# Optimization experiments

Hardware: AMD Instinct MI355X
Metric: run time of the kernel (lower is better)

## Reference

```python
import jax
import jax.numpy as jnp
from jax import lax

D_MODEL = 1024
BATCH = 32
SEQ = 2048
DEC_BATCH = 32
DEC_SEQ = 32
PAST_LEN = 4096

CHUNK = 64
N_META = 16
Q_BLOCK = 128
EPS = 1e-6
NEG = -1e30
MLA_HEADS = 8
QK_NOPE = 64
QK_ROPE = 32
V_DIM = 64
Q_LORA = 256
KV_LORA = 128
ROPE_BASE = 10000.0
ATTN_SCALE = (QK_NOPE + QK_ROPE) ** -0.5
MLA_DIM = MLA_HEADS * V_DIM
MLA_COLS = Q_LORA + KV_LORA + QK_ROPE
RWKV_HEADS = 8
RWKV_HEAD = 64
RWKV_DIM = RWKV_HEADS * RWKV_HEAD
DECAY_LORA = 64
AAA_LORA = 64
GATE_LORA = 128
LNX_EPS = 64e-5
RWKV_COLS = 3 * RWKV_DIM + DECAY_LORA + AAA_LORA + GATE_LORA
IN_COLS = MLA_COLS + RWKV_COLS
MIX_DIM = MLA_DIM + RWKV_DIM
D_FF = -(-8 * D_MODEL // (3 * 256)) * 256


def rmsnorm(x, g, eps=EPS):
    xf = x.astype(jnp.float32)
    y = xf * lax.rsqrt(jnp.mean(xf * xf, axis=-1, keepdims=True) + eps)
    return (y * g.astype(jnp.float32)).astype(x.dtype)


def rope(x, pos):
    half = x.shape[-1] // 2
    inv = ROPE_BASE ** (-jnp.arange(half, dtype=jnp.float32) / half)
    ang = pos.astype(jnp.float32)[:, None] * inv[None, :]
    shape = (ang.shape[0],) + (1,) * (x.ndim - 3) + (half,)
    cos = jnp.cos(ang).reshape(shape).astype(x.dtype)
    sin = jnp.sin(ang).reshape(shape).astype(x.dtype)
    x1, x2 = x[..., :half], x[..., half:]
    return jnp.concatenate([x1 * cos - x2 * sin, x1 * sin + x2 * cos], axis=-1)


def mla_kv_rows(p_mla, pos, kv_norm_g, kn_rope_g):
    c = rmsnorm(p_mla[..., Q_LORA:Q_LORA + KV_LORA], kv_norm_g)
    kr = rope(rmsnorm(p_mla[..., Q_LORA + KV_LORA:MLA_COLS], kn_rope_g), pos)
    return c, kr


def mla_queries(p_mla, pos, q_norm_g, w_q_up, qn_nope_g, qn_rope_g):
    b, l = p_mla.shape[:2]
    ql = rmsnorm(p_mla[..., :Q_LORA], q_norm_g)
    q = (ql @ w_q_up).reshape(b, l, MLA_HEADS, QK_NOPE + QK_ROPE)
    qn = rmsnorm(q[..., :QK_NOPE], qn_nope_g)
    qr = rope(rmsnorm(q[..., QK_NOPE:], qn_rope_g), pos)
    return qn, qr


def expand_latent(c, w_kv_up, kn_nope_g):
    b, l = c.shape[:2]
    kv = (c @ w_kv_up).reshape(b, l, MLA_HEADS, QK_NOPE + V_DIM)
    return rmsnorm(kv[..., :QK_NOPE], kn_nope_g), kv[..., QK_NOPE:]


def attend_block(qn, qr, q_chunk, kn, kr, v, k_chunk):
    s = jnp.einsum('bqhd,bkhd->bhqk', qn, kn) + jnp.einsum('bqhr,bkr->bhqk', qr, kr)
    s = s.astype(jnp.float32) * ATTN_SCALE
    mask = k_chunk[None, :] <= q_chunk[:, None]
    s = jnp.where(mask[None, None], s, NEG)
    p = jax.nn.softmax(s, axis=-1).astype(v.dtype)
    return jnp.einsum('bhqk,bkhd->bqhd', p, v)


def prompt_attention(qn, qr, q_chunk, kn, kr, v, k_chunk):
    b, s = qn.shape[:2]
    nb = s // Q_BLOCK

    def blocks(t):
        return jnp.swapaxes(t.reshape((b, nb, Q_BLOCK) + t.shape[2:]), 0, 1)

    out = lax.map(lambda a: attend_block(a[0], a[1], a[2], kn, kr, v, k_chunk),
                  (blocks(qn), blocks(qr), q_chunk.reshape(nb, Q_BLOCK)))
    return jnp.swapaxes(out, 0, 1).reshape(b, s, MLA_DIM)


def heads(t):
    return t.reshape(t.shape[:-1] + (RWKV_HEADS, RWKV_HEAD))


def rwkv_inputs(p_rw, prev, mu_shift, w0, w2, a0, a2, k_k, k_a):
    shifted = jnp.concatenate([prev[:, None, :].astype(p_rw.dtype), p_rw[:, :-1]], axis=1)
    xm = p_rw + (shifted - p_rw) * mu_shift
    o = RWKV_DIM
    r, k, v = xm[..., :o], xm[..., o:2 * o], xm[..., 2 * o:3 * o]
    wl = xm[..., 3 * o:3 * o + DECAY_LORA]
    al = xm[..., 3 * o + DECAY_LORA:3 * o + DECAY_LORA + AAA_LORA]
    gl = xm[..., 3 * o + DECAY_LORA + AAA_LORA:]
    w_log = -jax.nn.softplus(-(w0 + jnp.tanh(wl) @ w2).astype(jnp.float32)) - 0.5
    decay = jnp.exp(-jnp.exp(w_log))
    a = jax.nn.sigmoid((a0 + al @ a2).astype(jnp.float32))
    kk = heads((k * k_k).astype(jnp.float32))
    kk = kk / jnp.maximum(jnp.sqrt(jnp.sum(kk * kk, axis=-1, keepdims=True)), 1e-12)
    k_eff = k.astype(jnp.float32) * (1.0 + (a - 1.0) * k_a.astype(jnp.float32))
    return (heads(r.astype(jnp.float32)), heads(decay), heads(k_eff),
            heads(v.astype(jnp.float32)), kk, heads(a), gl)


def wkv_scan(s0, r, w, k, v, kk, a):
    def step(S, inp):
        r_t, w_t, k_t, v_t, kk_t, a_t = inp
        sa = jnp.einsum('bhvk,bhk->bhv', S, -kk_t)
        S = (S * w_t[:, :, None, :] + sa[..., None] * (kk_t * a_t)[:, :, None, :]
             + v_t[..., None] * k_t[:, :, None, :])
        return S, jnp.einsum('bhvk,bhk->bhv', S, r_t)

    xs = tuple(jnp.swapaxes(t, 0, 1) for t in (r, w, k, v, kk, a))
    S, ys = lax.scan(step, s0.astype(jnp.float32), xs)
    return S, jnp.swapaxes(ys, 0, 1)


def rwkv_out(y, r, k, v, gl, g2, r_k, lnx_g, lnx_b):
    b, l = y.shape[:2]
    mean = jnp.mean(y, axis=-1, keepdims=True)
    var = jnp.mean(jnp.square(y - mean), axis=-1, keepdims=True)
    yn = ((y - mean) * lax.rsqrt(var + LNX_EPS)).reshape(b, l, RWKV_DIM)
    yn = yn * lnx_g.astype(jnp.float32) + lnx_b.astype(jnp.float32)
    bonus = (jnp.sum(r * k * r_k.astype(jnp.float32), axis=-1, keepdims=True) * v).reshape(b, l, RWKV_DIM)
    g = jax.nn.sigmoid(gl) @ g2
    return (yn + bonus).astype(gl.dtype) * g


def layer_tail(x, attn, rw, attn_out_g, w_out, norm_ffn_g, w_gate, w_up, w_down):
    mix = jnp.concatenate([rmsnorm(attn, attn_out_g), rw], axis=-1)
    h = x + mix @ w_out
    u = rmsnorm(h, norm_ffn_g)
    return h + (jax.nn.silu(u @ w_gate) * (u @ w_up)) @ w_down


def setup_inputs(seed: int = 0) -> dict:
    key = jax.random.key(seed)
    ks = jax.random.split(key, 40)

    def nrm(k, shape, scale):
        return jax.random.normal(k, shape, jnp.float32) * scale

    return {
        'x_prompt': nrm(ks[0], (BATCH, SEQ, D_MODEL), 1.0),
        'x_sample': nrm(ks[1], (DEC_BATCH, DEC_SEQ, D_MODEL), 1.0),
        'cache_kv_latent': nrm(ks[2], (DEC_BATCH, PAST_LEN, KV_LORA), 1.0),
        'cache_k_rope': nrm(ks[3], (DEC_BATCH, PAST_LEN, QK_ROPE), 1.0),
        'state_wkv': nrm(ks[4], (DEC_BATCH, RWKV_HEADS, RWKV_HEAD, RWKV_HEAD), 0.1),
        'state_shift': nrm(ks[5], (DEC_BATCH, RWKV_COLS), 1.0),
        'meta_tokens': nrm(ks[6], (N_META, D_MODEL), 1.0),
        'norm_mix_g': 1.0 + nrm(ks[7], (D_MODEL,), 0.02),
        'w_in': nrm(ks[8], (D_MODEL, IN_COLS), D_MODEL ** -0.5),
        'q_norm_g': 1.0 + nrm(ks[9], (Q_LORA,), 0.02),
        'w_q_up': nrm(ks[10], (Q_LORA, MLA_HEADS * (QK_NOPE + QK_ROPE)), Q_LORA ** -0.5),
        'kv_norm_g': 1.0 + nrm(ks[11], (KV_LORA,), 0.02),
        'w_kv_up': nrm(ks[12], (KV_LORA, MLA_HEADS * (QK_NOPE + V_DIM)), KV_LORA ** -0.5),
        'qn_nope_g': 1.0 + nrm(ks[13], (QK_NOPE,), 0.02),
        'qn_rope_g': 1.0 + nrm(ks[14], (QK_ROPE,), 0.02),
        'kn_nope_g': 1.0 + nrm(ks[15], (QK_NOPE,), 0.02),
        'kn_rope_g': 1.0 + nrm(ks[16], (QK_ROPE,), 0.02),
        'attn_out_g': 1.0 + nrm(ks[17], (MLA_DIM,), 0.02),
        'mu_shift': jax.random.uniform(ks[18], (RWKV_COLS,), jnp.float32, 0.0, 1.0),
        'w0': jax.random.uniform(ks[19], (RWKV_DIM,), jnp.float32, -6.0, -1.0),
        'w2': nrm(ks[20], (DECAY_LORA, RWKV_DIM), 0.1 * DECAY_LORA ** -0.5),
        'a0': nrm(ks[21], (RWKV_DIM,), 0.1),
        'a2': nrm(ks[22], (AAA_LORA, RWKV_DIM), 0.5 * AAA_LORA ** -0.5),
        'g2': nrm(ks[23], (GATE_LORA, RWKV_DIM), GATE_LORA ** -0.5),
        'k_k': 0.85 + nrm(ks[24], (RWKV_DIM,), 0.02),
        'k_a': 1.0 + nrm(ks[25], (RWKV_DIM,), 0.02),
        'r_k': nrm(ks[26], (RWKV_HEADS, RWKV_HEAD), 0.1),
        'lnx_g': 1.0 + nrm(ks[27], (RWKV_DIM,), 0.02),
        'lnx_b': nrm(ks[28], (RWKV_DIM,), 0.02),
        'w_out': nrm(ks[29], (MIX_DIM, D_MODEL), MIX_DIM ** -0.5),
        'norm_ffn_g': 1.0 + nrm(ks[30], (D_MODEL,), 0.02),
        'w_gate': nrm(ks[31], (D_MODEL, D_FF), D_MODEL ** -0.5),
        'w_up': nrm(ks[32], (D_MODEL, D_FF), D_MODEL ** -0.5),
        'w_down': nrm(ks[33], (D_FF, D_MODEL), D_FF ** -0.5),
    }


def reference(x_prompt, x_sample, cache_kv_latent, cache_k_rope, state_wkv, state_shift,
              meta_tokens, norm_mix_g, w_in, q_norm_g, w_q_up, kv_norm_g, w_kv_up,
              qn_nope_g, qn_rope_g, kn_nope_g, kn_rope_g, attn_out_g, mu_shift, w0, w2,
              a0, a2, g2, k_k, k_a, r_k, lnx_g, lnx_b, w_out, norm_ffn_g, w_gate, w_up, w_down):
    b, s = x_prompt.shape[:2]
    L = N_META + s
    xf = jnp.concatenate([jnp.broadcast_to(meta_tokens.astype(x_prompt.dtype)[None], (b, N_META, D_MODEL)),
                          x_prompt], axis=1)
    proj = rmsnorm(xf, norm_mix_g) @ w_in
    p_mla, p_rw = proj[..., :MLA_COLS], proj[..., MLA_COLS:]
    pos = jnp.arange(L, dtype=jnp.int32)
    k_chunk = jnp.concatenate([jnp.full((N_META,), -1, jnp.int32),
                               jnp.arange(s, dtype=jnp.int32) // CHUNK])
    q_chunk = jnp.arange(s, dtype=jnp.int32) // CHUNK
    c_p, kr_p = mla_kv_rows(p_mla, pos, kv_norm_g, kn_rope_g)
    kn_p, v_p = expand_latent(c_p, w_kv_up, kn_nope_g)
    qn_p, qr_p = mla_queries(p_mla[:, N_META:], pos[N_META:], q_norm_g, w_q_up, qn_nope_g, qn_rope_g)
    attn_p = prompt_attention(qn_p, qr_p, q_chunk, kn_p, kr_p, v_p, k_chunk)
    r, w, k, v, kk, a, gl = rwkv_inputs(p_rw, jnp.zeros((b, RWKV_COLS), p_rw.dtype),
                                        mu_shift, w0, w2, a0, a2, k_k, k_a)
    wkv_p, y_rw = wkv_scan(jnp.zeros((b, RWKV_HEADS, RWKV_HEAD, RWKV_HEAD), jnp.float32),
                           r, w, k, v, kk, a)
    rw_p = rwkv_out(y_rw[:, N_META:], r[:, N_META:], k[:, N_META:], v[:, N_META:],
                    gl[:, N_META:], g2, r_k, lnx_g, lnx_b)
    y_prompt = layer_tail(x_prompt, attn_p, rw_p, attn_out_g, w_out, norm_ffn_g, w_gate, w_up, w_down)
    shift_p = p_rw[:, -1]

    db, ds = x_sample.shape[:2]
    past = cache_kv_latent.shape[1]
    proj_s = rmsnorm(x_sample, norm_mix_g) @ w_in
    ps_mla, ps_rw = proj_s[..., :MLA_COLS], proj_s[..., MLA_COLS:]
    pos_s = past + jnp.arange(ds, dtype=jnp.int32)
    c_s, kr_s = mla_kv_rows(ps_mla, pos_s, kv_norm_g, kn_rope_g)
# ... rest of the reference not shown
```

## Files before the change

### kernel.hip

```cpp
#include <hip/hip_runtime.h>
#include <hip/hip_cooperative_groups.h>
#include <cstdio>
#include <cstdint>
namespace cg = cooperative_groups;

namespace pg8 {
#define PG8_LAS __attribute__((address_space(3)))
typedef unsigned short bf16_t;
typedef short bf16x8 __attribute__((ext_vector_type(8)));
typedef float f32x4 __attribute__((ext_vector_type(4)));
typedef unsigned u32x4 __attribute__((ext_vector_type(4)));
constexpr int BM = 256, BK = 64, HALF = 128, HTB = HALF * BK * 2  , STAGE_BYTES = 8 * HTB, NXCD = 8, WGM = 8;

__host__ __device__ __forceinline__ int lds_byte(int r, int c) { const int st = (r >> 4) * 2 + (c >> 5), rr = r & 15, cc = c & 31, ob = rr * 64 + cc * 2; return st * 1024 + (ob ^ (((ob >> 9) & 1) << 5)); }
__host__ __device__ __forceinline__ void stage_rc(int b, int& R, int& C) { const int st = b / 1024, sb = b % 1024, swz = sb ^ (((sb >> 9) & 1) << 5); R = (st >> 1) * 16 + swz / 64; C = (st & 1) * 32 + (swz % 64) / 2; }
__host__ __device__ __forceinline__ int perm32(int rho) { const int n = rho >> 4, i = rho & 15; return 8 * (i >> 2) + 4 * n + (i & 3); }

struct Unit { int pm, pn, kc; };
struct Gemm { const bf16_t* A; const bf16_t* Bt; int M, N, K, Kc, wv; };

struct StaticOrder {
    int nM, nN, nwg, G, c;
    __host__ __device__ void init(int M, int N, int G_, int c_) { nM = M / BM; nN = N / BM; nwg = nM * nN; G = G_; c = c_; }
    __host__ __device__ bool next(int i, Unit& u) const {
// ... 350 lines not shown
    }
};
}

__device__ __forceinline__ float wsrc(const P& p, int mat, int n, int k) {
    switch (mat) {
    case 0: return n < INCOLS ? p.w_in[(size_t)k * INCOLS + n] : 0.f;
    case 1: return p.w_qup[(size_t)k * 768 + n];
    case 2: { const int pn = n >> 8, bj = (n >> 7) & 1, wc = (n >> 5) & 3, x = n & 31, slot = pn * 4 + wc;
              const int c = (slot & 7) * 128 + (slot < 8 ? 0 : 64) + 32 * bj + x;
              return p.w_kvup[(size_t)k * 1024 + c]; }
    case 3: { if (n < 512) return k < 64 ? p.w2[(size_t)k * 512 + n] : 0.f;
              if (n < 1024) return (k >= 64 && k < 128) ? p.a2[(size_t)(k - 64) * 512 + (n - 512)] : 0.f;
              return k >= 128 ? p.g2[(size_t)(k - 128) * 512 + (n - 1024)] : 0.f; }
    case 4: return p.w_out[(size_t)k * 1024 + n];
    case 5: { const int pn = n >> 8, r = n & 255; return r < 128 ? p.w_gate[(size_t)k * DFF + pn * 128 + r] : p.w_up[(size_t)k * DFF + pn * 128 + r - 128]; }
    default: return p.w_down[(size_t)k * 1024 + n];
    }
}
__device__ __forceinline__ const float* xn_src(const P& p, int row) {
    if (row < MP) { const int b = row / LP, t = row % LP; return t < NMETA ? p.meta + (size_t)t * DM : p.xp + ((size_t)b * SEQ + (t - NMETA)) * DM; }
    return p.xs + (size_t)(row - MP) * DM;
}
__device__ __forceinline__ void phase_e0(const P& p, int wv, LAS unsigned char* lds) {
    LAS float* T = (LAS float*)lds;
    const int tid_l = wv * 64 + lane_id(); const int tid = tid_l, lane = tid & 63, wave = tid >> 6;
    constexpr int NT = 3120;
#define E0_DECODE(T_, mat, K, n0, k0, dst) do { int r_; \
        if ((T_) < 576)       { mat = 0; r_ = (T_);        K = 1024; dst = (bf16_t*)(p.ws + WS_WIN); } \
        else if ((T_) < 624)  { mat = 1; r_ = (T_) - 576;  K = 256;  dst = (bf16_t*)(p.ws + WS_WQ); } \
        else if ((T_) < 656)  { mat = 2; r_ = (T_) - 624;  K = 128;  dst = (bf16_t*)(p.ws + WS_WKV); } \
        else if ((T_) < 752)  { mat = 3; r_ = (T_) - 656;  K = 256;  dst = (bf16_t*)(p.ws + WS_WL); } \
        else if ((T_) < 1008) { mat = 4; r_ = (T_) - 752;  K = 1024; dst = (bf16_t*)(p.ws + WS_WOUT); } \
        else if ((T_) < 2416) { mat = 5; r_ = (T_) - 1008; K = 1024; dst = (bf16_t*)(p.ws + WS_WGU); } \
        else                  { mat = 6; r_ = (T_) - 2416; K = 2816; dst = (bf16_t*)(p.ws + WS_WDN); } \
        const int nkt_ = K / 64; n0 = (r_ / nkt_) * 64; k0 = (r_ % nkt_) * 64; } while (0)
    {
        float v[8];
        int t = blockIdx.x;
        if (t < NT) { int mat, K, n0, k0; bf16_t* dst; E0_DECODE(t, mat, K, n0, k0, dst); (void)dst;
#pragma unroll
            for (int i = 0; i < 8; ++i) v[i] = wsrc(p, mat, n0 + (tid & 63), k0 + (tid >> 6) + 8 * i); }
        for (; t < NT; t += gridDim.x) {
            int mat, K, n0, k0; bf16_t* dst; E0_DECODE(t, mat, K, n0, k0, dst); (void)mat;
#pragma unroll
            for (int i = 0; i < 8; ++i) T[((tid >> 6) + 8 * i) * 65 + (tid & 63)] = v[i];
            __syncthreads();
            const int tn = t + gridDim.x;
            if (tn < NT) { int mat2, K2, n02, k02; bf16_t* dst2; E0_DECODE(tn, mat2, K2, n02, k02, dst2); (void)dst2;
#pragma unroll
                for (int i = 0; i < 8; ++i) v[i] = wsrc(p, mat2, n02 + (tid & 63), k02 + (tid >> 6) + 8 * i); }
#pragma unroll
            for (int i = 0; i < 4; ++i) { const int n = (tid >> 5) + 16 * i, kq = tid & 31;
                *(unsigned*)(dst + (size_t)(n0 + n) * K + k0 + 2 * kq) = pk2(T[(2 * kq) * 65 + n], T[(2 * kq + 1) * 65 + n]); }
            __syncthreads();
        }
    }
#undef E0_DECODE
    bf16_t* XN = (bf16_t*)(p.ws + WS_XN);
    f32x4 g[4];
#pragma unroll
    for (int j = 0; j < 4; ++j) g[j] = *(const f32x4*)(p.g_mix + 4 * lane + 256 * j);
    const int xstride = gridDim.x * 8;
    for (int row = blockIdx.x * 8 + wave; row < M1; row += 2 * xstride) {
        const int rowb = row + xstride; const bool hb = rowb < M1;
        const float* sa = xn_src(p, row); const float* sb = xn_src(p, hb ? rowb : row);
        f32x4 va[4], vb[4]; float ssa = 0.f, ssb = 0.f;
#pragma unroll
        for (int j = 0; j < 4; ++j) { va[j] = *(const f32x4*)(sa + 4 * lane + 256 * j); vb[j] = *(const f32x4*)(sb + 4 * lane + 256 * j); }
#pragma unroll
        for (int j = 0; j < 4; ++j) { ssa += (va[j][0] * va[j][0] + va[j][1] * va[j][1]) + (va[j][2] * va[j][2] + va[j][3] * va[j][3]);
                                      ssb += (vb[j][0] * vb[j][0] + vb[j][1] * vb[j][1]) + (vb[j][2] * vb[j][2] + vb[j][3] * vb[j][3]); }
        const float rsa = rsqrtf(wave_sum(ssa) * (1.0f / DM) + EPS), rsb = rsqrtf(wave_sum(ssb) * (1.0f / DM) + EPS);
#pragma unroll
        for (int j = 0; j < 4; ++j) { const f32x4 o = va[j] * g[j] * rsa; u32x2 w; w.x = pk2(o[0], o[1]); w.y = pk2(o[2], o[3]);
            *(u32x2*)(XN + (size_t)row * DM + 4 * lane + 256 * j) = w; }
        if (hb) {
#pragma unroll
            for (int j = 0; j < 4; ++j) { const f32x4 o = vb[j] * g[j] * rsb; u32x2 w; w.x = pk2(o[0], o[1]); w.y = pk2(o[2], o[3]);
                *(u32x2*)(XN + (size_t)rowb * DM + 4 * lane + 256 * j) = w; } }
    }
}

struct E1Raw { u32x2 q; unsigned c, kr; u32x2 cur[7], prv[7]; };
__device__ __forceinline__ void e1_load(E1Raw& R, const bf16_t* PROJ, int row, int lane) {
    const bf16_t* pr = PROJ + (size_t)row * NPROJ;
    R.q = *(const u32x2*)(pr + 4 * lane); R.c = *(const unsigned*)(pr + 256 + 2 * lane); R.kr = pr[384 + (lane & 31)];
#pragma unroll
    for (int idx = 0; idx < 7; ++idx) R.cur[idx] = *(const u32x2*)(pr + RW0 + 4 * lane + 256 * idx);
    const bool nofirst = row < MP ? (row % LP != 0) : (((row - MP) & 31) != 0);
#pragma unroll
    for (int idx = 0; idx < 7; ++idx) R.prv[idx] = nofirst ? *(const u32x2*)(pr - NPROJ + RW0 + 4 * lane + 256 * idx) : (u32x2){0u, 0u};
}
__device__ __forceinline__ void e1_finish(const P& p, const E1Raw& R, int row, int lane, f32x4 gq, f32x2 gkv, float gkr) {
    bf16_t* QL = (bf16_t*)(p.ws + WS_QL); bf16_t* CALL = (bf16_t*)(p.ws + WS_CALL); bf16_t* KRALL = (bf16_t*)(p.ws + WS_KRALL);
    bf16_t* RKV = (bf16_t*)(p.ws + WS_RKV); bf16_t* LIN = (bf16_t*)(p.ws + WS_LIN);
    const bool isP = row < MP;
        int b, t; if (isP) { b = row / LP; t = row % LP; } else { b = (row - MP) >> 5; t = (row - MP) & 31; }
        const int rowk = isP ? b * KPB + 48 + t : MKP + b * KSAMP + PAST + t;
        const float pos = isP ? (float)t : (float)(PAST + t);
        { const u32x2 raw = R.q; const float x0 = bflo(raw.x), x1 = bfhi(raw.x), x2 = bflo(raw.y), x3 = bfhi(raw.y);
          const float rs = rsqrtf(wave_sum((x0 * x0 + x1 * x1) + (x2 * x2 + x3 * x3)) * (1.0f / 256.0f) + EPS);
          u32x2 w; w.x = pk2(x0 * rs * gq[0], x1 * rs * gq[1]); w.y = pk2(x2 * rs * gq[2], x3 * rs * gq[3]);
          *(u32x2*)(QL + (size_t)row * 256 + 4 * lane) = w; }
        { const unsigned raw = R.c; const float x0 = bflo(raw), x1 = bfhi(raw);
          const float rs = rsqrtf(wave_sum(x0 * x0 + x1 * x1) * (1.0f / 128.0f) + EPS);
          const float c0 = x0 * rs * gkv[0], c1 = x1 * rs * gkv[1];
          float* dst = isP ? p.out + OFF_KVP + ((size_t)b * LP + t) * 128 : p.out + OFF_KVS + ((size_t)b * DSQ + t) * 128;
          *(f32x2*)(dst + 2 * lane) = (f32x2){c0, c1};
          *(unsigned*)(CALL + (size_t)rowk * 128 + 2 * lane) = pk2(c0, c1); }
        { const int j = lane & 31; const float x = bf2f(R.kr);
          float ss = x * x; ss += __shfl_xor(ss, 1); ss += __shfl_xor(ss, 2); ss += __shfl_xor(ss, 4); ss += __shfl_xor(ss, 8); ss += __shfl_xor(ss, 16);
          const float y = x * rsqrtf(ss * (1.0f / 32.0f) + EPS) * gkr;
          const float pa = __shfl_xor(y, 16);
          float c, s; rope_cs(pos, j & 15, c, s);
          const float o = j < 16 ? y * c - pa * s : pa * s + y * c;
          if (lane < 32) {
              float* dst = isP ? p.out + OFF_KRP + ((size_t)b * LP + t) * 32 : p.out + OFF_KRS + ((size_t)b * DSQ + t) * 32;
              dst[j] = o; KRALL[(size_t)rowk * 32 + j] = (bf16_t)(pk2(o, 0.f) & 0xffffu);
          } }
        const bool first = (t == 0), last = isP ? (t == LP - 1) : (t == DSQ - 1);
        float* shdst = isP ? p.out + OFF_SHP + (size_t)b * RWC : p.out + OFF_SHS + (size_t)b * RWC;
#pragma unroll
        for (int idx = 0; idx < 7; ++idx) {
            const int c = 4 * lane + 256 * idx;
            const u32x2 raw = R.cur[idx];
            const f32x4 cur = {bflo(raw.x), bfhi(raw.x), bflo(raw.y), bfhi(raw.y)};
            f32x4 prev;
            if (first) { if (isP) prev = (f32x4){0.f, 0.f, 0.f, 0.f}; else prev = *(const f32x4*)(p.sshift + (size_t)b * RWC + c); }
            else { const u32x2 rp = R.prv[idx]; prev = (f32x4){bflo(rp.x), bfhi(rp.x), bflo(rp.y), bfhi(rp.y)}; }
            const f32x4 mu = *(const f32x4*)(p.mu + c);
            f32x4 xm = cur + (prev - cur) * mu;
            if (last) *(f32x4*)(shdst + c) = cur;
            if (idx < 6) { u32x2 w; w.x = pk2(xm[0], xm[1]); w.y = pk2(xm[2], xm[3]); *(u32x2*)(RKV + (size_t)row * 1536 + c) = w; }
            else {
                const int lc = 4 * lane;
                if (lc < 64) {
#pragma unroll
                    for (int e = 0; e < 4; ++e) xm[e] = tanhf(xm[e]); }
                else if (lc >= 128) {
#pragma unroll
                    for (int e = 0; e < 4; ++e) xm[e] = sigmoidf_(xm[e]); }
                u32x2 w; w.x = pk2(xm[0], xm[1]); w.y = pk2(xm[2], xm[3]); *(u32x2*)(LIN + (size_t)row * 256 + lc) = w;
            }
        }
    }
__device__ __forceinline__ void phase_e1(const P& p, int wv) {
    const int tid_l = wv * 64 + lane_id(); const int tid = tid_l, lane = tid & 63, wave = tid >> 6;
    const bf16_t* PROJ = (const bf16_t*)(p.ws + WS_PROJ);
    bf16_t* QL = (bf16_t*)(p.ws + WS_QL); bf16_t* CALL = (bf16_t*)(p.ws + WS_CALL); bf16_t* KRALL = (bf16_t*)(p.ws + WS_KRALL);
    bf16_t* RKV = (bf16_t*)(p.ws + WS_RKV); bf16_t* LIN = (bf16_t*)(p.ws + WS_LIN);
    {
        const size_t gt = (size_t)blockIdx.x * 512 + tid, gs = (size_t)gridDim.x * 512;
        {
            constexpr size_t NV1 = (size_t)NB * PAST * 128 / 4, NV2 = (size_t)NB * PAST * 32 / 4;
            for (size_t e = gt; e < NV1; e += 4 * gs) {
                f32x4 v[4];
#pragma unroll
                for (int u = 0; u < 4; ++u) { const size_t ee = e + u * gs; v[u] = ee < NV1 ? *(const f32x4*)(p.ckv + ee * 4) : (f32x4){0.f, 0.f, 0.f, 0.f}; }
#pragma unroll
                for (int u = 0; u < 4; ++u) { const size_t ee = e + u * gs; if (ee < NV1) { const size_t idx = ee * 4; const int b = (int)(idx / ((size_t)PAST * 128)); const size_t rem = idx - (size_t)b * PAST * 128;
                    u32x2 w; w.x = pk2(v[u][0], v[u][1]); w.y = pk2(v[u][2], v[u][3]); *(u32x2*)(CALL + ((size_t)MKP + (size_t)b * KSAMP) * 128 + rem) = w; } }
            }
            for (size_t e = gt; e < NV2; e += 4 * gs) {
                f32x4 v[4];
#pragma unroll
                for (int u = 0; u < 4; ++u) { const size_t ee = e + u * gs; v[u] = ee < NV2 ? *(const f32x4*)(p.ckr + ee * 4) : (f32x4){0.f, 0.f, 0.f, 0.f}; }
#pragma unroll
                for (int u = 0; u < 4; ++u) { const size_t ee = e + u * gs; if (ee < NV2) { const size_t idx = ee * 4; const int b = (int)(idx / ((size_t)PAST * 32)); const size_t rem = idx - (size_t)b * PAST * 32;
                    u32x2 w; w.x = pk2(v[u][0], v[u][1]); w.y = pk2(v[u][2], v[u][3]); *(u32x2*)(KRALL + ((size_t)MKP + (size_t)b * KSAMP) * 32 + rem) = w; } }
            }
        }
        for (size_t e = gt; e < (size_t)NB * 48 * 128 / 4; e += gs) {
            const size_t idx = e * 4; const int b = (int)(idx / (48 * 128)); const size_t rem = idx - (size_t)b * 48 * 128;
            *(u32x2*)(CALL + (size_t)b * KPB * 128 + rem) = (u32x2){0u, 0u};
        }
        for (size_t e = gt; e < (size_t)NB * 48 * 32 / 4; e += gs) {
            const size_t idx = e * 4; const int b = (int)(idx / (48 * 32)); const size_t rem = idx - (size_t)b * 48 * 32;
            *(u32x2*)(KRALL + (size_t)b * KPB * 32 + rem) = (u32x2){0u, 0u};
        }
    }
    const f32x4 gq = *(const f32x4*)(p.g_q + 4 * lane);
    const f32x2 gkv = *(const f32x2*)(p.g_kv + 2 * lane);
    const float gkr = p.g_kr[lane & 31];
    const int e1stride = gridDim.x * 8;
    for (int row = blockIdx.x * 8 + wave; row < M1; row += 2 * e1stride) {
        const int rowb = row + e1stride; const bool hb = rowb < M1;
        E1Raw ra, rb;
        e1_load(ra, PROJ, row, lane); e1_load(rb, PROJ, hb ? rowb : row, lane);
        e1_finish(p, ra, row, lane, gq, gkv, gkr);
        if (hb) e1_finish(p, rb, rowb, lane, gq, gkv, gkr);
    }

}

template <int CTRL> __device__ __forceinline__ float dppf(float v) { return __uint_as_float(__builtin_amdgcn_update_dpp(0u, __float_as_uint(v), CTRL, 0xF, 0xF, true)); }
__device__ __forceinline__ float red8(float v) { v += dppf<0xB1>(v); v += dppf<0x4E>(v); v += dppf<0x141>(v); return v; }
__device__ __forceinline__ float red16d(float v) { v += dppf<0xB1>(v); v += dppf<0x4E>(v); v += dppf<0x141>(v); v += dppf<0x140>(v); return v; }

struct ScanPre { u32x2 r, k, v, lw, la, g; };
struct ScanKeep { f32x4 v; float bon; u32x2 g; };
struct ScanConst { f32x4 kk, ka, rk, lg, lb, w0, a0; };
constexpr int SC_BUF = 12416;

__device__ __forceinline__ void scan_load(ScanPre& q, const bf16_t* RKV, const bf16_t* LO, size_t row, int hc) {
    q.r = *(const u32x2*)(RKV + row * 1536 + hc); q.k = *(const u32x2*)(RKV + row * 1536 + 512 + hc); q.v = *(const u32x2*)(RKV + row * 1536 + 1024 + hc);
    q.lw = *(const u32x2*)(LO + row * 1536 + hc); q.la = *(const u32x2*)(LO + row * 1536 + 512 + hc); q.g = *(const u32x2*)(LO + row * 1536 + 1024 + hc);
}
__device__ __forceinline__ void scan_stage_a(const ScanPre& q, const ScanConst& C, LAS float* buf, int tt, int dq, ScanKeep& keep) {
    const f32x4 r = {bflo(q.r.x), bfhi(q.r.x), bflo(q.r.y), bfhi(q.r.y)}, k = {bflo(q.k.x), bfhi(q.k.x), bflo(q.k.y), bfhi(q.k.y)}, v = {bflo(q.v.x), bfhi(q.v.x), bflo(q.v.y), bfhi(q.v.y)};
    const f32x4 lw = (f32x4){bflo(q.lw.x), bfhi(q.lw.x), bflo(q.lw.y), bfhi(q.lw.y)} + C.w0, la = (f32x4){bflo(q.la.x), bfhi(q.la.x), bflo(q.la.y), bfhi(q.la.y)} + C.a0;
    f32x4 w, a;
#pragma unroll
    for (int c = 0; c < 4; ++c) { w[c] = __expf(-0.6065306597126334f * sigmoidf_(lw[c])); a[c] = sigmoidf_(la[c]); }
    const f32x4 kkr = k * C.kk;
    const float ss = red16d((kkr[0] * kkr[0] + kkr[1] * kkr[1]) + (kkr[2] * kkr[2] + kkr[3] * kkr[3]));
    const float inv = 1.0f / fmaxf(sqrtf(ss), 1e-12f);
    const f32x4 kk = kkr * inv;
    const f32x4 keff = k * (1.0f + (a - 1.0f) * C.ka);
    const f32x4 bb = a * kk, wr = w * r;
    const f32x4 t1 = bb * r, t2 = keff * r, t3 = t2 * C.rk;
    const float br = red16d((t1[0] + t1[1]) + (t1[2] + t1[3])), kr = red16d((t2[0] + t2[1]) + (t2[2] + t2[3])), bon = red16d((t3[0] + t3[1]) + (t3[2] + t3[3]));
    const int o = tt * 64 + 4 * dq;
    *(LAS f32x4*)(buf + o) = w; *(LAS f32x4*)(buf + 2048 + o) = bb; *(LAS f32x4*)(buf + 4096 + o) = keff; *(LAS f32x4*)(buf + 6144 + o) = kk; *(LAS f32x4*)(buf + 8192 + o) = wr; *(LAS f32x4*)(buf + 10240 + o) = v;
    if (dq == 0) *(LAS f32x4*)(buf + 12288 + tt * 4) = (f32x4){br, kr, bon, 0.f};
    keep.v = v; keep.bon = bon; keep.g = q.g;
}

struct ScanVec { f32x4 k0, k1, q0, q1, w0, w1, b0, b1, e0, e1, sc; float vi0, vi1; };
#define SV_DSR128(dst, addr, off) asm volatile("ds_read_b128 %0, %1 offset:" #off : "=v"(dst) : "v"(addr))
#define SV_DSR32(dst, addr, off) asm volatile("ds_read_b32 %0, %1 offset:" #off : "=v"(dst) : "v"(addr))
__device__ __forceinline__ void sv_issue(ScanVec& s, unsigned a_vec, unsigned a_sc, unsigned a_v) {
    SV_DSR128(s.k0, a_vec, 24576); SV_DSR128(s.k1, a_vec, 24592); SV_DSR128(s.q0, a_vec, 32768); SV_DSR128(s.q1, a_vec, 32784);
    SV_DSR128(s.sc, a_sc, 49152); SV_DSR32(s.vi0, a_v, 40960); SV_DSR32(s.vi1, a_v, 41088);
    SV_DSR128(s.w0, a_vec, 0); SV_DSR128(s.w1, a_vec, 16); SV_DSR128(s.b0, a_vec, 8192); SV_DSR128(s.b1, a_vec, 8208);
    SV_DSR128(s.e0, a_vec, 16384); SV_DSR128(s.e1, a_vec, 16400);
}
__device__ __forceinline__ void sv_wait(ScanVec& s) {
    asm volatile("s_waitcnt lgkmcnt(0)" : "+v"(s.k0), "+v"(s.k1), "+v"(s.q0), "+v"(s.q1), "+v"(s.w0), "+v"(s.w1), "+v"(s.b0), "+v"(s.b1), "+v"(s.e0), "+v"(s.e1), "+v"(s.sc), "+v"(s.vi0), "+v"(s.vi1));
}
__device__ __forceinline__ f32x2 lo2(f32x4 v) { return __builtin_shufflevector(v, v, 0, 1); }
__device__ __forceinline__ f32x2 hi2(f32x4 v) { return __builtin_shufflevector(v, v, 2, 3); }
__device__ __forceinline__ f32x2 fma2(f32x2 a, f32x2 b, f32x2 c) { return __builtin_elementwise_fma(a, b, c); }
__device__ __forceinline__ float sv_row(f32x2 (&S)[4], const ScanVec& s, float vi) {
    f32x2 a1 = S[0] * lo2(s.k0), a2 = S[0] * lo2(s.q0);
    a1 = fma2(S[1], hi2(s.k0), a1); a2 = fma2(S[1], hi2(s.q0), a2);
    a1 = fma2(S[2], lo2(s.k1), a1); a2 = fma2(S[2], lo2(s.q1), a2);
    a1 = fma2(S[3], hi2(s.k1), a1); a2 = fma2(S[3], hi2(s.q1), a2);
    const float d1 = red8(a1.x + a1.y), d2 = red8(a2.x + a2.y);
    const float sa = -d1;
    const float y = d2 + sa * s.sc[0] + vi * s.sc[1];
    const f32x2 sa2 = {sa, sa}, vi2 = {vi, vi};
    S[0] = fma2(S[0], lo2(s.w0), fma2(sa2, lo2(s.b0), vi2 * lo2(s.e0)));
    S[1] = fma2(S[1], hi2(s.w0), fma2(sa2, hi2(s.b0), vi2 * hi2(s.e0)));
    S[2] = fma2(S[2], lo2(s.w1), fma2(sa2, lo2(s.b1), vi2 * lo2(s.e1)));
    S[3] = fma2(S[3], hi2(s.w1), fma2(sa2, hi2(s.b1), vi2 * hi2(s.e1)));
    return y;
}
__device__ __forceinline__ void sv_step(f32x2 (&S0)[4], f32x2 (&S1)[4], const ScanVec& s, LAS float* Yc, int t, int i2, int j) {
    const float y0 = sv_row(S0, s, s.vi0), y1 = sv_row(S1, s, s.vi1);
    if (j == 0) { Yc[t * 64 + i2] = y0; Yc[t * 64 + 32 + i2] = y1; }
}
__device__ __forceinline__ void scan_stage_c(const ScanConst& C, const LAS float* buf, const LAS float* Yc, int tl, int dq, bool valid, u32x2 graw, bf16_t* dst) {
    const f32x4 y = *(const LAS f32x4*)(Yc + tl * 64 + 4 * dq);
    const float mean = red16d((y[0] + y[1]) + (y[2] + y[3])) * (1.0f / 64.0f);
    const f32x4 d = y - mean;
    const float var = red16d((d[0] * d[0] + d[1] * d[1]) + (d[2] * d[2] + d[3] * d[3])) * (1.0f / 64.0f);
    const f32x4 v = *(const LAS f32x4*)(buf + 10240 + tl * 64 + 4 * dq);
    const float bon = buf[12288 + tl * 4 + 2];
    if (valid) {
        const float rstd = rsqrtf(var + LNX_EPS);
        const f32x4 g = {bflo(graw.x), bfhi(graw.x), bflo(graw.y), bfhi(graw.y)};
        const f32x4 o = (d * rstd * C.lg + C.lb + v * bon) * g;
        u32x2 w; w.x = pk2(o[0], o[1]); w.y = pk2(o[2], o[3]);
        *(u32x2*)dst = w;
    }
}

__device__ __forceinline__ void scan_unit(const P& p, int wv, LAS unsigned char* lds, int row1_base, int nsteps, const float* s0, float* s_out, int first_out, int row2_base, int h) {
    const int tid_l = wv * 64 + lane_id(); const int tid = tid_l;
    const bool is_rec = tid < 256;
    LAS float* BUF = (LAS float*)lds;
    LAS float* Y = BUF + 2 * SC_BUF;
    const bf16_t* RKV = (const bf16_t*)(p.ws + WS_RKV); const bf16_t* LO = (const bf16_t*)(p.ws + WS_E);
    bf16_t* MIX = (bf16_t*)(p.ws + WS_MIX);
    const int nch = (nsteps + 31) >> 5;
    __syncthreads();
    if (is_rec) {
        const int i2 = tid >> 3, j = tid & 7;
        f32x2 S0[4], S1[4];
        if (s0) { const f32x4 a = *(const f32x4*)(s0 + i2 * 64 + 8 * j), b = *(const f32x4*)(s0 + i2 * 64 + 8 * j + 4), c = *(const f32x4*)(s0 + (i2 + 32) * 64 + 8 * j), d = *(const f32x4*)(s0 + (i2 + 32) * 64 + 8 * j + 4);
            S0[0] = lo2(a); S0[1] = hi2(a); S0[2] = lo2(b); S0[3] = hi2(b); S1[0] = lo2(c); S1[1] = hi2(c); S1[2] = lo2(d); S1[3] = hi2(d); }
        else {
#pragma unroll
            for (int cc = 0; cc < 4; ++cc) { S0[cc] = (f32x2){0.f, 0.f}; S1[cc] = (f32x2){0.f, 0.f}; } }
        const unsigned lbase = (unsigned)(unsigned long long)BUF;
        __syncthreads();
        for (int c = 0; c < nch; ++c) {
            const int c0 = c * 32, T = (nsteps - c0) < 32 ? (nsteps - c0) : 32;
            LAS float* Yc = Y + (c & 1) * 2048;
            const unsigned bb = lbase + (unsigned)(c & 1) * (SC_BUF * 4u);
            unsigned a_vec = bb + 32u * j, a_sc = bb, a_v = bb + 4u * i2;
            ScanVec va, vb;
            sv_issue(va, a_vec, a_sc, a_v); sv_wait(va);
            for (int t = 0; t < T; t += 2) {
                sv_issue(vb, a_vec + 256u, a_sc + 16u, a_v + 256u);
                sv_step(S0, S1, va, Yc, t, i2, j);
                sv_wait(vb);
                const unsigned adv = (t + 2 < T) ? 2u : 1u;
                a_vec += 256u * adv; a_sc += 16u * adv; a_v += 256u * adv;
                sv_issue(va, a_vec, a_sc, a_v);
                sv_step(S0, S1, vb, Yc, t + 1, i2, j);
                sv_wait(va);
            }
            __syncthreads();
        }
        float* so = s_out + i2 * 64 + 8 * j;
        *(f32x4*)so = (f32x4){S0[0].x, S0[0].y, S0[1].x, S0[1].y}; *(f32x4*)(so + 4) = (f32x4){S0[2].x, S0[2].y, S0[3].x, S0[3].y};
        *(f32x4*)(so + 2048) = (f32x4){S1[0].x, S1[0].y, S1[1].x, S1[1].y}; *(f32x4*)(so + 2052) = (f32x4){S1[2].x, S1[2].y, S1[3].x, S1[3].y};
    } else {
        const int ptid = tid - 256, tt = ptid >> 4, dq = ptid & 15, hc = h * 64 + 4 * dq;
        ScanConst C;
        C.kk = *(const f32x4*)(p.k_k + hc); C.ka = *(const f32x4*)(p.k_a + hc); C.rk = *(const f32x4*)(p.r_k + hc);
        C.lg = *(const f32x4*)(p.lnx_g + hc); C.lb = *(const f32x4*)(p.lnx_b + hc); C.w0 = *(const f32x4*)(p.w0 + hc); C.a0 = *(const f32x4*)(p.a0 + hc);
        ScanPre pa, pb; ScanKeep kdummy;
        pa.r = pa.k = pa.v = pa.lw = pa.la = pa.g = (u32x2){0u, 0u}; pb = pa;
        if (tt < nsteps) scan_load(pa, RKV, LO, (size_t)(row1_base + tt), hc);
        if (tt + 16 < nsteps) scan_load(pb, RKV, LO, (size_t)(row1_base + tt + 16), hc);
        if (tt < nsteps) scan_stage_a(pa, C, BUF, tt, dq, kdummy);
        if (tt + 16 < nsteps) scan_stage_a(pb, C, BUF, tt + 16, dq, kdummy);
        if (32 + tt < nsteps) scan_load(pa, RKV, LO, (size_t)(row1_base + 32 + tt), hc);
        if (48 + tt < nsteps) scan_load(pb, RKV, LO, (size_t)(row1_base + 48 + tt), hc);
        __syncthreads();
        for (int c = 0; c < nch; ++c) {
            const int c0 = c * 32;
            if (c >= 1) {
                const int pc0 = c0 - 32; const LAS float* bufp = BUF + ((c - 1) & 1) * SC_BUF; const LAS float* Yp = Y + ((c - 1) & 1) * 2048;
                const int tok0 = pc0 + tt, tok1 = pc0 + tt + 16;
                const bool v0 = tok0 >= first_out, v1 = tok1 >= first_out;
                u32x2 g0 = {0u, 0u}, g1 = {0u, 0u};
                if (v0) g0 = *(const u32x2*)(LO + (size_t)(row1_base + tok0) * 1536 + 1024 + hc);
                if (v1) g1 = *(const u32x2*)(LO + (size_t)(row1_base + tok1) * 1536 + 1024 + hc);
                scan_stage_c(C, bufp, Yp, tt, dq, v0, g0, MIX + (size_t)(row2_base + tok0 - first_out) * 1024 + 512 + hc);
                scan_stage_c(C, bufp, Yp, tt + 16, dq, v1, g1, MIX + (size_t)(row2_base + tok1 - first_out) * 1024 + 512 + hc);
            }
            if (c0 + 32 + tt < nsteps) scan_stage_a(pa, C, BUF + ((c + 1) & 1) * SC_BUF, tt, dq, kdummy);
            if (c0 + 48 + tt < nsteps) scan_stage_a(pb, C, BUF + ((c + 1) & 1) * SC_BUF, tt + 16, dq, kdummy);
            if (c0 + 64 + tt < nsteps) scan_load(pa, RKV, LO, (size_t)(row1_base + c0 + 64 + tt), hc);
            if (c0 + 80 + tt < nsteps) scan_load(pb, RKV, LO, (size_t)(row1_base + c0 + 80 + tt), hc);
            __syncthreads();
        }
        {
            const int c = nch - 1, pc0 = c * 32, T = nsteps - pc0; const LAS float* bufp = BUF + (c & 1) * SC_BUF; const LAS float* Yp = Y + (c & 1) * 2048;
            const int tok0 = pc0 + tt, tok1 = pc0 + tt + 16;
            const bool v0 = tt < T && tok0 >= first_out, v1 = tt + 16 < T && tok1 >= first_out;
            u32x2 g0 = {0u, 0u}, g1 = {0u, 0u};
            if (v0) g0 = *(const u32x2*)(LO + (size_t)(row1_base + tok0) * 1536 + 1024 + hc);
            if (v1) g1 = *(const u32x2*)(LO + (size_t)(row1_base + tok1) * 1536 + 1024 + hc);
            scan_stage_c(C, bufp, Yp, tt, dq, v0, g0, MIX + (size_t)(row2_base + tok0 - first_out) * 1024 + 512 + hc);
            scan_stage_c(C, bufp, Yp, tt + 16, dq, v1, g1, MIX + (size_t)(row2_base + tok1 - first_out) * 1024 + 512 + hc);
        }
    }
}
__device__ __forceinline__ void phase_scan(const P& p, int wv, LAS unsigned char* lds) {
    for (int u = blockIdx.x; u < 512; u += gridDim.x) {
        const int uu = u & 255, b = uu >> 3, h = uu & 7;
        if (u < 256) scan_unit(p, wv, lds, b * LP, LP, nullptr, p.out + OFF_WKVP + (size_t)uu * 4096, NMETA, b * SEQ, h);
        else scan_unit(p, wv, lds, MP + b * DSQ, DSQ, p.swkv + (size_t)uu * 4096, p.out + OFF_WKVS + (size_t)uu * 4096, 0, M2P + b * DSQ, h);
    }
}

__device__ __forceinline__ int crow(int r, int hi) { return (r & 3) + 8 * (r >> 2) + 4 * hi; }
constexpr float ATT_THR = 12.0f;
__device__ __forceinline__ float xhalf_max(float v) { const auto rr = __builtin_amdgcn_permlane32_swap(__float_as_uint(v), __float_as_uint(v), false, false); return fmaxf(__uint_as_float(rr[0]), __uint_as_float(rr[1])); }
__device__ __forceinline__ float xhalf_sum(float v) { const auto rr = __builtin_amdgcn_permlane32_swap(__float_as_uint(v), __float_as_uint(v), false, false); return __uint_as_float(rr[0]) + __uint_as_float(rr[1]); }
__device__ __forceinline__ void att_blk(const LAS unsigned char* Kc, const LAS unsigned char* Vimg, const bf16x8 (&qf)[6], float& m, float& l, f32x16 (&O)[2], int lane, int nmask) {
    const int q = lane & 31, hi = lane >> 5;
    f32x16 s; const float nm = -m;
#pragma unroll
    for (int r = 0; r < 16; ++r) s[r] = nm;
#pragma unroll
    for (int i = 0; i < 6; ++i) { const bf16x8 kf = *(const LAS bf16x8*)(Kc + q * 208 + (16 * i + 8 * hi) * 2); s = __builtin_amdgcn_mfma_f32_32x32x16_bf16(kf, qf[i], s, 0, 0, 0); }
    if (nmask > 0) {
#pragma unroll
        for (int r = 0; r < 16; ++r) if (crow(r, hi) < nmask) s[r] = -1e30f; }
    float mx = fmaxf(s[0], s[1]);
#pragma unroll
    for (int r = 2; r < 16; r += 2) mx = fmaxf(fmaxf(mx, s[r]), s[r + 1]);
    if (__builtin_amdgcn_ballot_w64(mx > ATT_THR) != 0ull) {
        const float delta = fmaxf(xhalf_max(mx), 0.f), alpha = __builtin_amdgcn_exp2f(-delta);
        m += delta; l *= alpha;
#pragma unroll
        for (int r = 0; r < 16; ++r) { O[0][r] *= alpha; O[1][r] *= alpha; s[r] -= delta; }
    }
    float rsum = 0.f;
#pragma unroll
    for (int r = 0; r < 16; ++r) { s[r] = __builtin_amdgcn_exp2f(s[r]); rsum += s[r]; }
    l += rsum;
    bf16x8 pb[2];
#pragma unroll
    for (int i = 0; i < 2; ++i) { u32x4 w; w.x = pk2(s[8 * i + 0], s[8 * i + 1]); w.y = pk2(s[8 * i + 2], s[8 * i + 3]); w.z = pk2(s[8 * i + 4], s[8 * i + 5]); w.w = pk2(s[8 * i + 6], s[8 * i + 7]);
        pb[i] = __builtin_bit_cast(bf16x8, w); }
    typedef short v4i16_t __attribute__((ext_vector_type(4)));
    const int li = lane & 15, g16 = lane >> 4;
    const LAS unsigned char* vb = Vimg + (4 * hi + (li >> 2)) * 192 + (16 * (g16 & 1) + 4 * (li & 3)) * 2;
#pragma unroll
    for (int db = 0; db < 2; ++db)
#pragma unroll
        for (int i = 0; i < 2; ++i) {
            const v4i16_t lo = __builtin_amdgcn_ds_read_tr16_b64_v4i16((LAS v4i16_t*)(vb + (16 * i) * 192 + 64 * db));
            const v4i16_t hh = __builtin_amdgcn_ds_read_tr16_b64_v4i16((LAS v4i16_t*)(vb + (16 * i + 8) * 192 + 64 * db));
            const bf16x8 vf = {lo[0], lo[1], lo[2], lo[3], hh[0], hh[1], hh[2], hh[3]};
            O[db] = __builtin_amdgcn_mfma_f32_32x32x16_bf16(vf, pb[i], O[db], 0, 0, 0); }
}
__device__ __forceinline__ void att_tile64(const LAS unsigned char* Kc, const LAS unsigned char* Vimg, const bf16x8 (&qf)[6], float& m, float& l, f32x16 (&O)[2], int lane) {
    const int q = lane & 31, hi = lane >> 5;
    f32x16 s0, s1; const float nm = -m;
#pragma unroll
    for (int r = 0; r < 16; ++r) { s0[r] = nm; s1[r] = nm; }
#pragma unroll
    for (int i = 0; i < 6; ++i) {
        const bf16x8 k0 = *(const LAS bf16x8*)(Kc + q * 208 + (16 * i + 8 * hi) * 2), k1 = *(const LAS bf16x8*)(Kc + (32 + q) * 208 + (16 * i + 8 * hi) * 2);
        s0 = __builtin_amdgcn_mfma_f32_32x32x16_bf16(k0, qf[i], s0, 0, 0, 0); s1 = __builtin_amdgcn_mfma_f32_32x32x16_bf16(k1, qf[i], s1, 0, 0, 0); }
    float mx = fmaxf(s0[0], s1[0]);
#pragma unroll
    for (int r = 1; r < 16; ++r) mx = fmaxf(fmaxf(mx, s0[r]), s1[r]);
    if (__builtin_amdgcn_ballot_w64(mx > ATT_THR) != 0ull) {
        const float delta = fmaxf(xhalf_max(mx), 0.f), alpha = __builtin_amdgcn_exp2f(-delta);
        m += delta; l *= alpha;
#pragma unroll
        for (int r = 0; r < 16; ++r) { O[0][r] *= alpha; O[1][r] *= alpha; s0[r] -= delta; s1[r] -= delta; }
    }
    float rs0 = 0.f, rs1 = 0.f;
#pragma unroll
    for (int r = 0; r < 16; ++r) { s0[r] = __builtin_amdgcn_exp2f(s0[r]); s1[r] = __builtin_amdgcn_exp2f(s1[r]); rs0 += s0[r]; rs1 += s1[r]; }
    l += rs0 + rs1;
    bf16x8 pb[4];
#pragma unroll
    for (int i = 0; i < 2; ++i) { u32x4 w; w.x = pk2(s0[8 * i + 0], s0[8 * i + 1]); w.y = pk2(s0[8 * i + 2], s0[8 * i + 3]); w.z = pk2(s0[8 * i + 4], s0[8 * i + 5]); w.w = pk2(s0[8 * i + 6], s0[8 * i + 7]);
        pb[i] = __builtin_bit_cast(bf16x8, w);
        u32x4 x; x.x = pk2(s1[8 * i + 0], s1[8 * i + 1]); x.y = pk2(s1[8 * i + 2], s1[8 * i + 3]); x.z = pk2(s1[8 * i + 4], s1[8 * i + 5]); x.w = pk2(s1[8 * i + 6], s1[8 * i + 7]);
        pb[2 + i] = __builtin_bit_cast(bf16x8, x); }
    typedef short v4i16_t __attribute__((ext_vector_type(4)));
    const int li = lane & 15, g16 = lane >> 4;
    const LAS unsigned char* vb = Vimg + (4 * hi + (li >> 2)) * 192 + (16 * (g16 & 1) + 4 * (li & 3)) * 2;
#pragma unroll
    for (int i = 0; i < 4; ++i)
#pragma unroll
        for (int db = 0; db < 2; ++db) {
            const v4i16_t lo = __builtin_amdgcn_ds_read_tr16_b64_v4i16((LAS v4i16_t*)(vb + (16 * i) * 192 + 64 * db));
            const v4i16_t hh = __builtin_amdgcn_ds_read_tr16_b64_v4i16((LAS v4i16_t*)(vb + (16 * i + 8) * 192 + 64 * db));
            const bf16x8 vf = {lo[0], lo[1], lo[2], lo[3], hh[0], hh[1], hh[2], hh[3]};
            O[db] = __builtin_amdgcn_mfma_f32_32x32x16_bf16(vf, pb[i], O[db], 0, 0, 0); }
}
__device__ __forceinline__ int kpos(int key) { return (key & ~12) | ((key & 4) << 1) | ((key & 8) >> 1); }

__device__ __forceinline__ void load_q(bf16x8 (&qf)[6], const bf16_t* qrow, float pos, const float* gn, const float* gr, const float* gkn, int hi) {
    float x[6][8];
#pragma unroll
    for (int i = 0; i < 6; ++i) { const u32x4 raw = *(const u32x4*)(qrow + 16 * i + 8 * hi);
        x[i][0] = bflo(raw.x); x[i][1] = bfhi(raw.x); x[i][2] = bflo(raw.y); x[i][3] = bfhi(raw.y); x[i][4] = bflo(raw.z); x[i][5] = bfhi(raw.z); x[i][6] = bflo(raw.w); x[i][7] = bfhi(raw.w); }
    float ssn = 0.f, ssr = 0.f;
#pragma unroll
    for (int i = 0; i < 4; ++i)
#pragma unroll
        for (int e = 0; e < 8; ++e) ssn += x[i][e] * x[i][e];
#pragma unroll
    for (int i = 4; i < 6; ++i)
#pragma unroll
        for (int e = 0; e < 8; ++e) ssr += x[i][e] * x[i][e];
    ssn += __shfl_xor(ssn, 32); ssr += __shfl_xor(ssr, 32);
    const float rsn = rsqrtf(ssn * (1.0f / 64.0f) + EPS) * QSCALE, rsr = rsqrtf(ssr * (1.0f / 32.0f) + EPS) * QSCALE;
#pragma unroll
    for (int i = 0; i < 4; ++i) { float o[8];
#pragma unroll
        for (int e = 0; e < 8; ++e) o[e] = x[i][e] * rsn * (gn[16 * i + 8 * hi + e] * gkn[16 * i + 8 * hi + e]);
        u32x4 w; w.x = pk2(o[0], o[1]); w.y = pk2(o[2], o[3]); w.z = pk2(o[4], o[5]); w.w = pk2(o[6], o[7]); qf[i] = __builtin_bit_cast(bf16x8, w); }
    float o1[8], o2[8];
#pragma unroll
    for (int e = 0; e < 8; ++e) { const int j = 8 * hi + e; float c, s; rope_cs(pos, j, c, s);
        const float x1 = x[4][e] * rsr * gr[j], x2 = x[5][e] * rsr * gr[16 + j];
        o1[e] = x1 * c - x2 * s; o2[e] = x1 * s + x2 * c; }
    { u32x4 w; w.x = pk2(o1[0], o1[1]); w.y = pk2(o1[2], o1[3]); w.z = pk2(o1[4], o1[5]); w.w = pk2(o1[6], o1[7]); qf[4] = __builtin_bit_cast(bf16x8, w); }
    { u32x4 w; w.x = pk2(o2[0], o2[1]); w.y = pk2(o2[2], o2[3]); w.z = pk2(o2[4], o2[5]); w.w = pk2(o2[6], o2[7]); qf[5] = __builtin_bit_cast(bf16x8, w); }
}

constexpr int AT_KB = 64 * 208, AT_VB = 64 * 192, AT_BUF = AT_KB + AT_VB;
__device__ __forceinline__ void attn_prompt_unit(const P& p, int wv, LAS unsigned char* lds, int b, int h) {
    const int tid_l = wv * 64 + lane_id(); const int tid = tid_l, lane = tid & 63, w = tid >> 6, q = lane & 31, hi = lane >> 5;
    const bf16_t* Qb = (const bf16_t*)(p.ws + WS_Q); const bf16_t* KN = (const bf16_t*)(p.ws + WS_KN); const bf16_t* Vb = (const bf16_t*)(p.ws + WS_V);
    const bf16_t* KR = (const bf16_t*)(p.ws + WS_KRALL); bf16_t* ATT = (bf16_t*)(p.ws + WS_ATT);
    const int key = tid >> 3, part = tid & 7, key2 = tid >> 2, part2 = tid & 3;
    const size_t rowk_b = (size_t)b * KPB;
    for (int qt = 0; qt < 8; ++qt) {
        const size_t row1 = (size_t)b * LP + NMETA + 256 * qt + 32 * w + q;
        bf16x8 qf[6];
        load_q(qf, Qb + row1 * 768 + h * 96, (float)(NMETA + 256 * qt + 32 * w + q), p.g_qn, p.g_qr, p.g_kn, hi);
        const int cmax = 4 * qt + (w >> 1) + 1, ntile = 4 * qt + 5;
        float m = 0.f, l = 0.f; f32x16 O[2];
#pragma unroll
        for (int r = 0; r < 16; ++r) { O[0][r] = 0.f; O[1][r] = 0.f; }
        u32x4 rkn0, rkr0, rv0, rkn1, rkr1, rv1;
        rkr0 = rkr1 = (u32x4){0u, 0u, 0u, 0u};
#define AT_LOAD(S, JT) do { const size_t rk_ = rowk_b + 64 * (size_t)(JT); \
            rkn##S = *(const u32x4*)(KN + (rk_ + key) * 512 + h * 64 + 8 * part); rv##S = *(const u32x4*)(Vb + (rk_ + key) * 512 + h * 64 + 8 * part); \
            if (tid < 256) rkr##S = *(const u32x4*)(KR + (rk_ + key2) * 32 + 8 * part2); } while (0)
#define AT_STAGE(S, BUFI) do { LAS unsigned char* Kc_ = lds + (BUFI) * AT_BUF; LAS unsigned char* VT_ = Kc_ + AT_KB; \
            *(LAS u32x4*)(Kc_ + key * 208 + part * 16) = rkn##S; if (tid < 256) *(LAS u32x4*)(Kc_ + key2 * 208 + 128 + part2 * 16) = rkr##S; \
            *(LAS u32x4*)(VT_ + key * 192 + part * 16) = rv##S; } while (0)
#define AT_COMPUTE(JT, BUFI) do { if ((JT) <= cmax) { const LAS unsigned char* Kc_ = lds + (BUFI) * AT_BUF; const LAS unsigned char* VT_ = Kc_ + AT_KB; \
            if ((JT) > 0) att_tile64(Kc_, VT_, qf, m, l, O, lane); else att_blk(Kc_ + 32 * 208, VT_ + 32 * 192, qf, m, l, O, lane, 16); } } while (0)
        AT_LOAD(0, 0); AT_LOAD(1, 1);
        for (int jt = 0; jt < ntile; jt += 2) {
            AT_STAGE(0, 0);
            if (jt + 2 < ntile) AT_LOAD(0, jt + 2);
            __syncthreads();
            AT_COMPUTE(jt, 0);
            if (jt + 1 < ntile) {
                AT_STAGE(1, 1);
                if (jt + 3 < ntile) AT_LOAD(1, jt + 3);
                __syncthreads();
// ... 347 lines not shown
```

Before: 3.018 ms.

## Overlap past-cache fp32-to-bf16 conversion with the RWKV scan loop

Moves the grid-wide conversion of the past kv-latent and rope-key caches out of phase_e1 and into the chunk loop of the prompt scan units. Each of the 256 prompt scan units now converts its own slice, loading before the chunk's stage work and storing after it. The goal is to hide this bandwidth-bound copy behind the latency-bound sequential scan. In exchange the scan loop carries extra loads and registers, and correctness depends on the cached rows not being read before the scan phase finishes and on the per-unit slice size covering the whole buffer.

```diff
diff --git a/kernel.hip b/kernel.hip
--- a/kernel.hip
+++ b/kernel.hip
@@ -526,25 +526,6 @@
     bf16_t* RKV = (bf16_t*)(p.ws + WS_RKV); bf16_t* LIN = (bf16_t*)(p.ws + WS_LIN);
     {
         const size_t gt = (size_t)blockIdx.x * 512 + tid, gs = (size_t)gridDim.x * 512;
-        {
-            constexpr size_t NV1 = (size_t)NB * PAST * 128 / 4, NV2 = (size_t)NB * PAST * 32 / 4;
-            for (size_t e = gt; e < NV1; e += 4 * gs) {
-                f32x4 v[4];
-#pragma unroll
-                for (int u = 0; u < 4; ++u) { const size_t ee = e + u * gs; v[u] = ee < NV1 ? *(const f32x4*)(p.ckv + ee * 4) : (f32x4){0.f, 0.f, 0.f, 0.f}; }
-#pragma unroll
-                for (int u = 0; u < 4; ++u) { const size_t ee = e + u * gs; if (ee < NV1) { const size_t idx = ee * 4; const int b = (int)(idx / ((size_t)PAST * 128)); const size_t rem = idx - (size_t)b * PAST * 128;
-                    u32x2 w; w.x = pk2(v[u][0], v[u][1]); w.y = pk2(v[u][2], v[u][3]); *(u32x2*)(CALL + ((size_t)MKP + (size_t)b * KSAMP) * 128 + rem) = w; } }
-            }
-            for (size_t e = gt; e < NV2; e += 4 * gs) {
-                f32x4 v[4];
-#pragma unroll
-                for (int u = 0; u < 4; ++u) { const size_t ee = e + u * gs; v[u] = ee < NV2 ? *(const f32x4*)(p.ckr + ee * 4) : (f32x4){0.f, 0.f, 0.f, 0.f}; }
-#pragma unroll
-                for (int u = 0; u < 4; ++u) { const size_t ee = e + u * gs; if (ee < NV2) { const size_t idx = ee * 4; const int b = (int)(idx / ((size_t)PAST * 32)); const size_t rem = idx - (size_t)b * PAST * 32;
-                    u32x2 w; w.x = pk2(v[u][0], v[u][1]); w.y = pk2(v[u][2], v[u][3]); *(u32x2*)(KRALL + ((size_t)MKP + (size_t)b * KSAMP) * 32 + rem) = w; } }
-            }
-        }
         for (size_t e = gt; e < (size_t)NB * 48 * 128 / 4; e += gs) {
             const size_t idx = e * 4; const int b = (int)(idx / (48 * 128)); const size_t rem = idx - (size_t)b * 48 * 128;
             *(u32x2*)(CALL + (size_t)b * KPB * 128 + rem) = (u32x2){0u, 0u};
@@ -651,7 +632,24 @@
     }
 }
 
-__device__ __forceinline__ void scan_unit(const P& p, int wv, LAS unsigned char* lds, int row1_base, int nsteps, const float* s0, float* s_out, int first_out, int row2_base, int h) {
+constexpr int BG_PER_UNIT = 20480;
+constexpr size_t BG_NV1 = (size_t)NB * PAST * 128 / 4;
+__device__ __forceinline__ bool bg_load(const P& p, int uu, int li, f32x4& v) {
+    if (uu < 0 || li >= BG_PER_UNIT) return false;
+    const size_t g = (size_t)uu * BG_PER_UNIT + li;
+    v = g < BG_NV1 ? *(const f32x4*)(p.ckv + g * 4) : *(const f32x4*)(p.ckr + (g - BG_NV1) * 4);
+    return true;
+}
+__device__ __forceinline__ void bg_store(const P& p, int uu, int li, const f32x4& v) {
+    const size_t g = (size_t)uu * BG_PER_UNIT + li;
+    u32x2 w; w.x = pk2(v[0], v[1]); w.y = pk2(v[2], v[3]);
+    if (g < BG_NV1) { const size_t idx = g * 4; const int b = (int)(idx / ((size_t)PAST * 128)); const size_t rem = idx - (size_t)b * PAST * 128;
+        *(u32x2*)((bf16_t*)(p.ws + WS_CALL) + ((size_t)MKP + (size_t)b * KSAMP) * 128 + rem) = w; }
+    else { const size_t idx = (g - BG_NV1) * 4; const int b = (int)(idx / ((size_t)PAST * 32)); const size_t rem = idx - (size_t)b * PAST * 32;
+        *(u32x2*)((bf16_t*)(p.ws + WS_KRALL) + ((size_t)MKP + (size_t)b * KSAMP) * 32 + rem) = w; }
+}
+
+__device__ __forceinline__ void scan_unit(const P& p, int wv, LAS unsigned char* lds, int row1_base, int nsteps, const float* s0, float* s_out, int first_out, int row2_base, int h, int bg_unit) {
     const int tid_l = wv * 64 + lane_id(); const int tid = tid_l;
     const bool is_rec = tid < 256;
     LAS float* BUF = (LAS float*)lds;
@@ -708,6 +706,8 @@
         __syncthreads();
         for (int c = 0; c < nch; ++c) {
             const int c0 = c * 32;
+            f32x4 bg0, bg1; const int bgl0 = (2 * c) * 256 + ptid, bgl1 = (2 * c + 1) * 256 + ptid;
+            const bool hb0 = bg_load(p, bg_unit, bgl0, bg0), hb1 = bg_load(p, bg_unit, bgl1, bg1);
             if (c >= 1) {
                 const int pc0 = c0 - 32; const LAS float* bufp = BUF + ((c - 1) & 1) * SC_BUF; const LAS float* Yp = Y + ((c - 1) & 1) * 2048;
                 const int tok0 = pc0 + tt, tok1 = pc0 + tt + 16;
@@ -722,6 +722,8 @@
             if (c0 + 48 + tt < nsteps) scan_stage_a(pb, C, BUF + ((c + 1) & 1) * SC_BUF, tt + 16, dq, kdummy);
             if (c0 + 64 + tt < nsteps) scan_load(pa, RKV, LO, (size_t)(row1_base + c0 + 64 + tt), hc);
             if (c0 + 80 + tt < nsteps) scan_load(pb, RKV, LO, (size_t)(row1_base + c0 + 80 + tt), hc);
+            if (hb0) bg_store(p, bg_unit, bgl0, bg0);
+            if (hb1) bg_store(p, bg_unit, bgl1, bg1);
             __syncthreads();
         }
         {
@@ -739,8 +741,8 @@
 __device__ __forceinline__ void phase_scan(const P& p, int wv, LAS unsigned char* lds) {
     for (int u = blockIdx.x; u < 512; u += gridDim.x) {
         const int uu = u & 255, b = uu >> 3, h = uu & 7;
-        if (u < 256) scan_unit(p, wv, lds, b * LP, LP, nullptr, p.out + OFF_WKVP + (size_t)uu * 4096, NMETA, b * SEQ, h);
-        else scan_unit(p, wv, lds, MP + b * DSQ, DSQ, p.swkv + (size_t)uu * 4096, p.out + OFF_WKVS + (size_t)uu * 4096, 0, M2P + b * DSQ, h);
+        if (u < 256) scan_unit(p, wv, lds, b * LP, LP, nullptr, p.out + OFF_WKVP + (size_t)uu * 4096, NMETA, b * SEQ, h, uu);
+        else scan_unit(p, wv, lds, MP + b * DSQ, DSQ, p.swkv + (size_t)uu * 4096, p.out + OFF_WKVS + (size_t)uu * 4096, 0, M2P + b * DSQ, h, -1);
     }
 }
 
```

After: 3.018 ms. Within noise of the previous version (-0.0%).
